# Kernel optimization log

Hardware: AMD Instinct MI355X
Metric: run time of the kernel (lower is better)

Reference implementation:

```python
"""Hybrid YOCO-style decoder trunk: DEPTH pre-norm residual layers.

Layers 0..N_A-1: differential attention (Diff-Transformer) with a shared T5
relative-position bias, followed by a SwiGLU FFN.
After the last A layer (including its FFN) one shared K/V is computed from the
residual stream; layers N_A..DEPTH-1 use stick-breaking attention (no softmax,
no positional encoding, strictly causal) against that single K/V, each with its
own query/output projections, followed by a SwiGLU FFN. Final RMSNorm.

Input  x: (BATCH, SEQ, D_MODEL) float32
Output  : (BATCH, SEQ, D_MODEL)
"""
import math
import jax, jax.numpy as jnp
from jax import lax

D_MODEL = 2048
BATCH = 2
SEQ = 8192
DEPTH = 4

N_A = DEPTH // 2
N_B = DEPTH - N_A
DIFF_HEADS = 16
DIFF_HEAD_DIM = D_MODEL // DIFF_HEADS // 2
DIFF_V_DIM = 2 * DIFF_HEAD_DIM
SB_HEADS = 16
SB_HEAD_DIM = D_MODEL // SB_HEADS
D_FF = -(-8 * D_MODEL // (3 * 256)) * 256
N_BUCKETS = 32
MAX_DISTANCE = 128
Q_BLOCK = 128
RMS_EPS = 1e-5


def rmsnorm(x, g):
    xf = x.astype(jnp.float32)
    y = xf * lax.rsqrt(jnp.mean(xf * xf, axis=-1, keepdims=True) + RMS_EPS)
    return (y * g.astype(jnp.float32)).astype(x.dtype)


def t5_bucket(rel):
    """Causal T5 bucket of distance rel = q_pos - k_pos (>= 0 where used)."""
    max_exact = N_BUCKETS // 2
    n = jnp.maximum(rel, 0)
    nf = jnp.maximum(n, 1).astype(jnp.float32)
    large = max_exact + (jnp.log(nf / max_exact) / math.log(MAX_DISTANCE / max_exact)
                         * (N_BUCKETS - max_exact)).astype(jnp.int32)
    large = jnp.minimum(large, N_BUCKETS - 1)
    return jnp.where(n < max_exact, n, large)


def lambda_init_fn(layer):
    return 0.8 - 0.6 * math.exp(-0.3 * layer)


def diff_attention(h, w_qkv, w_o, lq1, lk1, lq2, lk2, subln_g, rel_bias, lambda_init):
    B, S, _ = h.shape
    H, dh, dv = DIFF_HEADS, DIFF_HEAD_DIM, DIFF_V_DIM
    nb = S // Q_BLOCK
    qkv = h @ w_qkv
    q, k, v = jnp.split(qkv, 3, axis=-1)
    q = q.reshape(B, S, 2 * H, dh).transpose(0, 2, 1, 3) * (dh ** -0.5)
    k = k.reshape(B, S, 2 * H, dh).transpose(0, 2, 1, 3)
    v = v.reshape(B, S, H, dv).transpose(0, 2, 1, 3)
    lam = (jnp.exp(jnp.sum(lq1.astype(jnp.float32) * lk1.astype(jnp.float32)))
           - jnp.exp(jnp.sum(lq2.astype(jnp.float32) * lk2.astype(jnp.float32)))
           + lambda_init)
    k_pos = jnp.arange(S)
    qb = q.reshape(B, 2 * H, nb, Q_BLOCK, dh).transpose(2, 0, 1, 3, 4)

    def block(args):
        qi, i = args
        q_pos = i * Q_BLOCK + jnp.arange(Q_BLOCK)
        rel = q_pos[:, None] - k_pos[None, :]
        bias = jnp.transpose(rel_bias[t5_bucket(rel)], (2, 0, 1)).astype(jnp.float32)
        s = jnp.einsum('bhqd,bhkd->bhqk', qi, k).astype(jnp.float32)
        s = s.reshape(B, H, 2, Q_BLOCK, S) + bias[None, :, None]
        s = jnp.where(rel >= 0, s, -jnp.inf)
        p = jax.nn.softmax(s, axis=-1)
        a = p[:, :, 0] - lam * p[:, :, 1]
        return jnp.einsum('bhqk,bhkd->bhqd', a.astype(v.dtype), v)

    o = lax.map(block, (qb, jnp.arange(nb)))
    o = o.transpose(1, 2, 0, 3, 4).reshape(B, H, S, dv)
    o = rmsnorm(o, subln_g) * (1.0 - lambda_init)
    o = o.transpose(0, 2, 1, 3).reshape(B, S, H * dv)
    return o @ w_o


def shared_kv(h, kv_norm_g, w_kv):
    B, S, _ = h.shape
    kv = rmsnorm(h, kv_norm_g) @ w_kv
    k, v = jnp.split(kv, 2, axis=-1)
    k = k.reshape(B, S, SB_HEADS, SB_HEAD_DIM).transpose(0, 2, 1, 3)
    v = v.reshape(B, S, SB_HEADS, SB_HEAD_DIM).transpose(0, 2, 1, 3)
    return k, v


def stick_breaking(h, w_q, w_o, k, v):
    B, S, _ = h.shape
    H, dh = SB_HEADS, SB_HEAD_DIM
    nb = S // Q_BLOCK
    q = (h @ w_q).reshape(B, S, H, dh).transpose(0, 2, 1, 3) * (dh ** -0.5)
    qb = q.reshape(B, H, nb, Q_BLOCK, dh).transpose(2, 0, 1, 3, 4)
    k_pos = jnp.arange(S)

    def block(args):
        qi, i = args
        q_pos = i * Q_BLOCK + jnp.arange(Q_BLOCK)
        causal = k_pos[None, :] < q_pos[:, None]
        z = jnp.einsum('bhqd,bhkd->bhqk', qi, k).astype(jnp.float32)
        log_not = jnp.where(causal, jax.nn.log_sigmoid(-z), 0.0)
        after = lax.cumsum(log_not, axis=log_not.ndim - 1, reverse=True) - log_not
        a = jnp.where(causal, jnp.exp(jax.nn.log_sigmoid(z) + after), 0.0)
        return jnp.einsum('bhqk,bhkd->bhqd', a.astype(v.dtype), v)

    o = lax.map(block, (qb, jnp.arange(nb)))
    o = o.transpose(1, 0, 3, 2, 4).reshape(B, S, H * dh)
    return o @ w_o


def swiglu(h, w_gate, w_up, w_down):
    return (jax.nn.silu(h @ w_gate) * (h @ w_up)) @ w_down


def setup_inputs(seed: int = 0) -> dict:
    key = jax.random.key(seed)
    ks = jax.random.split(key, 20)
    D, F = D_MODEL, D_FF
    f32 = jnp.float32

    def w(k, shape, fan_in):
        return jax.random.normal(k, shape, f32) * (fan_in ** -0.5)

    def gain(k, shape):
        return 1.0 + 0.02 * jax.random.normal(k, shape, f32)

    return {
        "x": jax.random.normal(ks[0], (BATCH, SEQ, D), f32),
        "rel_bias": 0.5 * jax.random.normal(ks[1], (N_BUCKETS, DIFF_HEADS), f32),
        "attn_norm_g": gain(ks[2], (DEPTH, D)),
        "ffn_norm_g": gain(ks[3], (DEPTH, D)),
        "diff_w_qkv": w(ks[4], (N_A, D, 3 * D), D),
        "diff_w_o": w(ks[5], (N_A, D, D), D),
        "diff_lambda_q1": 0.1 * jax.random.normal(ks[6], (N_A, DIFF_HEAD_DIM), f32),
        "diff_lambda_k1": 0.1 * jax.random.normal(ks[7], (N_A, DIFF_HEAD_DIM), f32),
        "diff_lambda_q2": 0.1 * jax.random.normal(ks[8], (N_A, DIFF_HEAD_DIM), f32),
        "diff_lambda_k2": 0.1 * jax.random.normal(ks[9], (N_A, DIFF_HEAD_DIM), f32),
        "diff_subln_g": gain(ks[10], (N_A, DIFF_V_DIM)),
        "kv_norm_g": gain(ks[11], (D,)),
        "sb_w_kv": w(ks[12], (D, 2 * D), D),
        "sb_w_q": w(ks[13], (N_B, D, D), D),
        "sb_w_o": w(ks[14], (N_B, D, D), D),
        "ffn_w_gate": w(ks[15], (DEPTH, D, F), D),
        "ffn_w_up": w(ks[16], (DEPTH, D, F), D),
        "ffn_w_down": w(ks[17], (DEPTH, F, D), F),
        "final_norm_g": gain(ks[18], (D,)),
    }


def reference(x, rel_bias, attn_norm_g, ffn_norm_g, diff_w_qkv, diff_w_o,
              diff_lambda_q1, diff_lambda_k1, diff_lambda_q2, diff_lambda_k2,
              diff_subln_g, kv_norm_g, sb_w_kv, sb_w_q, sb_w_o,
              ffn_w_gate, ffn_w_up, ffn_w_down, final_norm_g):
    h = x
    k_sh = v_sh = None
    for l in range(DEPTH):
        if l == N_A:
            k_sh, v_sh = shared_kv(h, kv_norm_g, sb_w_kv)
        hn = rmsnorm(h, attn_norm_g[l])
        if l < N_A:
            mix = diff_attention(hn, diff_w_qkv[l], diff_w_o[l],
                                 diff_lambda_q1[l], diff_lambda_k1[l],
                                 diff_lambda_q2[l], diff_lambda_k2[l],
                                 diff_subln_g[l], rel_bias, lambda_init_fn(l))
        else:
            j = l - N_A
            mix = stick_breaking(hn, sb_w_q[j], sb_w_o[j], k_sh, v_sh)
        h = h + mix
        h = h + swiglu(rmsnorm(h, ffn_norm_g[l]), ffn_w_gate[l], ffn_w_up[l], ffn_w_down[l])
    return rmsnorm(h, final_norm_g)
```

## Files before the change

### kernel.hip

```cpp
#include <hip/hip_runtime.h>
#include <hip/hip_cooperative_groups.h>
#include <cstdio>
#include <cstdint>
#include <cmath>
namespace cg = cooperative_groups;
namespace pg8 {
#define PG8_LAS __attribute__((address_space(3)))
typedef unsigned short bf16_t;
typedef short bf16x8 __attribute__((ext_vector_type(8)));
typedef float f32x4 __attribute__((ext_vector_type(4)));
typedef unsigned u32x4 __attribute__((ext_vector_type(4)));
constexpr int BM = 256, BK = 64, HALF = 128, HTB = HALF * BK * 2  , STAGE_BYTES = 8 * HTB, NXCD = 8, WGM = 8;

__host__ __device__ __forceinline__ int lds_byte(int r, int c) { const int st = (r >> 4) * 2 + (c >> 5), rr = r & 15, cc = c & 31, ob = rr * 64 + cc * 2; return st * 1024 + (ob ^ (((ob >> 9) & 1) << 5)); }
__host__ __device__ __forceinline__ void stage_rc(int b, int& R, int& C) { const int st = b / 1024, sb = b % 1024, swz = sb ^ (((sb >> 9) & 1) << 5); R = (st >> 1) * 16 + swz / 64; C = (st & 1) * 32 + (swz % 64) / 2; }
__host__ __device__ __forceinline__ int perm32(int rho) { const int n = rho >> 4, i = rho & 15; return 8 * (i >> 2) + 4 * n + (i & 3); }

struct Unit { int pm, pn; };
struct Gemm { const bf16_t* A; const bf16_t* Bt; int M, N, K; };

struct StaticOrder {
    int nM, nN, nwg, G, c;
    __host__ __device__ void init(int M, int N, int G_, int c_) { nM = M / BM; nN = N / BM; nwg = nM * nN; G = G_; c = c_; }
    __host__ __device__ bool next(int i, Unit& u) const {
// ... 6 lines not shown
    __device__ __forceinline__ void done(const Unit&) const {}
};

__device__ __forceinline__ unsigned cvt_pk_bf16(float lo, float hi) { unsigned r; asm volatile("v_cvt_pk_bf16_f32 %0, %1, %2" : "=v"(r) : "v"(lo), "v"(hi)); return r; }
typedef float f32x2 __attribute__((ext_vector_type(2)));

typedef unsigned u32x2e __attribute__((ext_vector_type(2)));
struct EpiBf16 {
    static constexpr bool PERM = true, AFTER_DRAIN = false;
    bf16_t* O; int ldc; int split_cols; size_t split_stride; float scale0;
    __device__ __forceinline__ void operator()(const f32x4 (&acc)[2][2][4][2], const Unit& u, int wr, int wc, int fr, int fq) const {
        const int row0 = u.pm * BM + wr * 64 + fr; int colt = u.pn * BM; bf16_t* base = O;
        float sc = 1.f; if (split_cols) { const int t = colt / split_cols; base += (size_t)t * split_stride; colt -= t * split_cols; if (t == 0) sc = scale0; }
        const int col0 = colt + wc * 32 + 8 * fq;
#pragma unroll
        for (int ai = 0; ai < 2; ++ai)
#pragma unroll
            for (int m = 0; m < 4; ++m) { bf16_t* rowp = base + (size_t)(row0 + ai * HALF + m * 16) * ldc + col0;
#pragma unroll
                for (int bj = 0; bj < 2; ++bj) { f32x4 v0 = acc[ai][bj][m][0] * sc, v1 = acc[ai][bj][m][1] * sc;
                    u32x4 w; w.x = cvt_pk_bf16(v0[0], v0[1]); w.y = cvt_pk_bf16(v0[2], v0[3]); w.z = cvt_pk_bf16(v1[0], v1[1]); w.w = cvt_pk_bf16(v1[2], v1[3]);
                    *(u32x4*)(rowp + bj * HALF) = w; } }
    }
};
struct EpiRes {
    static constexpr bool PERM = false, AFTER_DRAIN = false;
    const float* base; float* out; int ldc;
    __device__ __forceinline__ void operator()(const f32x4 (&acc)[2][2][4][2], const Unit& u, int wr, int wc, int fr, int fq) const {
        const int col0 = u.pn * BM + wc * 32 + 4 * fq;
#pragma unroll
        for (int ai = 0; ai < 2; ++ai)
#pragma unroll
            for (int m = 0; m < 4; ++m) { const size_t off = (size_t)(u.pm * BM + ai * HALF + wr * 64 + m * 16 + fr) * ldc + col0;
#pragma unroll
                for (int bj = 0; bj < 2; ++bj)
#pragma unroll
                    for (int n = 0; n < 2; ++n) { const f32x4 bs = *(const f32x4*)(base + off + bj * HALF + n * 16); *(f32x4*)(out + off + bj * HALF + n * 16) = bs + acc[ai][bj][m][n]; } }
    }
};
struct EpiSwiGLU {
    static constexpr bool PERM = true, AFTER_DRAIN = false;
    bf16_t* O; int ldc;
    __device__ __forceinline__ static float silu_mul(float g, float u) { return g * u * __builtin_amdgcn_rcpf(1.0f + __builtin_amdgcn_exp2f(-1.4426950408889634f * g)); }
    __device__ __forceinline__ void operator()(const f32x4 (&acc)[2][2][4][2], const Unit& u, int wr, int wc, int fr, int fq) const {
        const int row0 = u.pm * BM + wr * 64 + fr; const int col0 = u.pn * HALF + wc * 32 + 8 * fq;
#pragma unroll
        for (int ai = 0; ai < 2; ++ai)
#pragma unroll
            for (int m = 0; m < 4; ++m) { bf16_t* rowp = O + (size_t)(row0 + ai * HALF + m * 16) * ldc + col0;
                const f32x4 g0 = acc[ai][0][m][0], g1 = acc[ai][0][m][1], u0 = acc[ai][1][m][0], u1 = acc[ai][1][m][1];
                u32x4 w; w.x = cvt_pk_bf16(silu_mul(g0[0], u0[0]), silu_mul(g0[1], u0[1])); w.y = cvt_pk_bf16(silu_mul(g0[2], u0[2]), silu_mul(g0[3], u0[3]));
                w.z = cvt_pk_bf16(silu_mul(g1[0], u1[0]), silu_mul(g1[1], u1[1])); w.w = cvt_pk_bf16(silu_mul(g1[2], u1[2]), silu_mul(g1[3], u1[3]));
                *(u32x4*)rowp = w; }
    }
};

template <class Epi, class Sched, bool ALIGN_EPI = false, bool SP2 = false>
__device__ __forceinline__ void gemm_phase(PG8_LAS unsigned char* lds, const Gemm g, const Sched& S, const Epi& E) {
    int tid_ = threadIdx.x; asm volatile("" : "+v"(tid_));
    const int tid = tid_, wid = __builtin_amdgcn_readfirstlane(tid >> 6), lane = tid & 63, wr = wid >> 2, wc = wid & 3, fr = lane & 15, fq = lane >> 4;
    const int K = g.K, nt = K / BK;
    unsigned voffA[2], voffB[2];
#pragma unroll
    for (int i = 0; i < 2; ++i) { int R, C; stage_rc(tid * 16 + i * 8192, R, C); const int Rb = Epi::PERM ? ((R & ~31) + perm32(R & 31)) : R;
        voffA[i] = (unsigned)(R * K + C) * 2u; voffB[i] = (unsigned)(Rb * K + C) * 2u; }
    const size_t kstep = (size_t)(BK * 2);
    const size_t hstep = (size_t)HALF * K * 2;
    const size_t tstep = 2 * hstep;
    const unsigned ldsw = (unsigned)wid * 1024u;
    const int aoff = lds_byte(wr * 64 + fr, fq * 8), boff = lds_byte(wc * 32 + fr, fq * 8);
#define PG8_SA(b, h) (((b) * 2 + (h)) * HTB)
#define PG8_SB(b, h) ((4 + (b) * 2 + (h)) * HTB)
#define PG8_STAGE(bufoff, gbase, voff) do { _Pragma("unroll") for (int _i = 0; _i < 2; ++_i) \
        __builtin_amdgcn_global_load_lds((const unsigned*)((const char*)(gbase) + (voff)[_i]), (PG8_LAS unsigned*)(lds + (bufoff) + ldsw + _i * 8192), 16, 0, 0); } while (0)
#define PG8_LDA(dst, b, h) do { _Pragma("unroll") for (int m = 0; m < 4; ++m) _Pragma("unroll") for (int k = 0; k < 2; ++k) dst[m][k] = *(const PG8_LAS bf16x8*)(lds + PG8_SA(b, h) + aoff + m * 2048 + k * 1024); } while (0)
#define PG8_LDB(dst, b, h) do { _Pragma("unroll") for (int n = 0; n < 2; ++n) _Pragma("unroll") for (int k = 0; k < 2; ++k) dst[n][k] = *(const PG8_LAS bf16x8*)(lds + PG8_SB(b, h) + boff + n * 2048 + k * 1024); } while (0)
#define PG8_MMA(ai, bj, At, Bt) do { __builtin_amdgcn_s_setprio(1); _Pragma("unroll") for (int m = 0; m < 4; ++m) _Pragma("unroll") for (int n = 0; n < 2; ++n) _Pragma("unroll") for (int k = 0; k < 2; ++k) \
        acc[ai][bj][m][n] = __builtin_amdgcn_mfma_f32_16x16x32_bf16(Bt[n][k], At[m][k], acc[ai][bj][m][n], 0, 0, 0); __builtin_amdgcn_s_setprio(0); } while (0)
#define PG8_WAIT_V(n) asm volatile("s_waitcnt vmcnt(" #n ")" ::: "memory")
#define PG8_WAIT_L(n) asm volatile("s_waitcnt lgkmcnt(" #n ")" ::: "memory")
#define PG8_BAR __builtin_amdgcn_s_barrier()
#define PG8_SCHED __builtin_amdgcn_sched_barrier(0)
    Unit cur, nxt; int ui = 0;
    if (!S.next(0, cur)) return;
    f32x4 acc[2][2][4][2];
#pragma unroll
    for (int a = 0; a < 2; ++a)
#pragma unroll
        for (int b = 0; b < 2; ++b)
#pragma unroll
            for (int m = 0; m < 4; ++m)
#pragma unroll
                for (int n = 0; n < 2; ++n) acc[a][b][m][n] = (f32x4){0.f, 0.f, 0.f, 0.f};
    bf16x8 At[4][2], B0[2][2], B1[2][2];
    const char* cA = (const char*)g.A + (size_t)cur.pm * tstep; const char* cB = (const char*)g.Bt + (size_t)cur.pn * tstep;
    S.a_ready(cur);
    if constexpr (SP2) {
        PG8_STAGE(PG8_SB(0, 0), cB, voffB); PG8_STAGE(PG8_SB(0, 1), cB + hstep, voffB); PG8_STAGE(PG8_SA(0, 0), cA, voffA); PG8_STAGE(PG8_SA(0, 1), cA + hstep, voffA);
        if (wr == 1) PG8_BAR;
        PG8_WAIT_V(2); PG8_BAR;
        PG8_STAGE(PG8_SB(1, 0), cB + kstep, voffB); PG8_STAGE(PG8_SA(1, 0), cA + kstep, voffA); PG8_STAGE(PG8_SB(1, 1), cB + hstep + kstep, voffB);
        PG8_WAIT_V(6); PG8_BAR;
    } else {
        PG8_STAGE(PG8_SB(0, 0), cB, voffB); PG8_STAGE(PG8_SA(0, 0), cA, voffA); PG8_STAGE(PG8_SB(0, 1), cB + hstep, voffB); PG8_STAGE(PG8_SA(0, 1), cA + hstep, voffA);
        if (wr == 1) PG8_BAR;
        PG8_WAIT_V(4); PG8_BAR;
// ... 47 lines not shown
#pragma unroll
                for (int m = 0; m < 4; ++m)
#pragma unroll
                    for (int n = 0; n < 2; ++n) acc[a][b][m][n] = (f32x4){0.f, 0.f, 0.f, 0.f};
        cur = nxt; cA = nA; cB = nB; ++ui;
        if constexpr (ALIGN_EPI) { if (wr == 1) PG8_BAR; }
    }
    PG8_WAIT_V(0);
    if constexpr (!ALIGN_EPI) { if (wr == 0) PG8_BAR; }
    PG8_BAR;
    if constexpr (Epi::AFTER_DRAIN) { E.fused(acc, cur, wr, wc, fr, fq, lds, wid, lane); S.done(cur); }
#undef PG8_SA
#undef PG8_SB
#undef PG8_STAGE
#undef PG8_LDA
#undef PG8_LDB
#undef PG8_MMA
#undef PG8_WAIT_V
#undef PG8_WAIT_L
#undef PG8_BAR
#undef PG8_SCHED
}
}

#define LAS __attribute__((address_space(3)))
typedef unsigned short bf16;
typedef short bf16x8 __attribute__((ext_vector_type(8)));
typedef float f32x4 __attribute__((ext_vector_type(4)));
typedef float f32x16 __attribute__((ext_vector_type(16)));
typedef unsigned u32x4 __attribute__((ext_vector_type(4)));
typedef unsigned u32x2 __attribute__((ext_vector_type(2)));

constexpr int NWAVES = 8, NTHREADS = 512;
constexpr int BATCH = 2, SEQ = 8192, DM = 2048, FF = 5632, MTOK = BATCH * SEQ;
constexpr float RMS_EPS = 1e-5f;
constexpr float LOG2E = 1.4426950408889634f, LN2 = 0.6931471805599453f;
constexpr int LDS_BYTES = 147456;

constexpr size_t MiB = 1u << 20;
constexpr size_t WS_WQKV = 2 * MiB;
constexpr size_t WS_WO   = WS_WQKV + 48 * MiB;
constexpr size_t WS_WKV  = WS_WO + 16 * MiB;
constexpr size_t WS_WSQ  = WS_WKV + 16 * MiB;
constexpr size_t WS_WSO  = WS_WSQ + 16 * MiB;
constexpr size_t WS_WGU  = WS_WSO + 16 * MiB;
constexpr size_t WS_WD   = WS_WGU + 176 * MiB;
constexpr size_t WS_XN   = WS_WD + 88 * MiB;
constexpr size_t WS_BIG  = WS_XN + 64 * MiB;
constexpr size_t WS_KS   = WS_BIG + 192 * MiB;
constexpr size_t WS_VTS  = WS_KS + 64 * MiB;
constexpr size_t WS_END  = WS_VTS + 64 * MiB;

__device__ __forceinline__ int fresh_tid() { int t = threadIdx.x; asm volatile("" : "+v"(t)); return t; }
__device__ __forceinline__ float wave_sum(float v) {
#pragma unroll
    for (int o = 1; o < 64; o <<= 1) v += __shfl_xor(v, o);
    return v;
}
__device__ __forceinline__ unsigned cvtpk(float lo, float hi) { unsigned r; asm volatile("v_cvt_pk_bf16_f32 %0, %1, %2" : "=v"(r) : "v"(lo), "v"(hi)); return r; }
__device__ __forceinline__ float swap32(float v) {
    auto rr = __builtin_amdgcn_permlane32_swap(__float_as_uint(v), __float_as_uint(v), false, false);
    return (threadIdx.x & 32) ? __uint_as_float(rr[0]) : __uint_as_float(rr[1]);
}

__device__ __forceinline__ void transpose_item(const float* W, int K, int N, bf16* WT, int mode, LAS float* scr, int item, int lane) {
    const int nblk = N / 32, kb = item / nblk, nb = item % nblk, k0 = 64 * kb, n0 = 32 * nb;
    int drow = n0;
    if (mode == 1) drow = 256 * (n0 >> 7) + (n0 & 127);
    if (mode == 2) drow = 256 * (n0 >> 7) + 128 + (n0 & 127);
#pragma unroll 8
    for (int i = 0; i < 32; ++i) { const int kk = 2 * i + (lane >> 5); scr[kk * 33 + (lane & 31)] = W[(size_t)(k0 + kk) * N + n0 + (lane & 31)]; }
    asm volatile("s_waitcnt lgkmcnt(0)" ::: "memory");
    const int c = lane & 7;
#pragma unroll
    for (int j = 0; j < 4; ++j) { const int n = (lane >> 3) + 8 * j; const LAS float* s = scr + (8 * c) * 33 + n;
        u32x4 o; o.x = cvtpk(s[0 * 33], s[1 * 33]); o.y = cvtpk(s[2 * 33], s[3 * 33]); o.z = cvtpk(s[4 * 33], s[5 * 33]); o.w = cvtpk(s[6 * 33], s[7 * 33]);
        *(u32x4*)(WT + (size_t)(drow + n) * K + k0 + 8 * c) = o; }
    asm volatile("s_waitcnt lgkmcnt(0)" ::: "memory");
}

__device__ __forceinline__ void norm_rows(const float* src, const float* g1, bf16* d1, const float* g2, bf16* d2, int gw, int ngw) {
    const int lane = fresh_tid() & 63;
    for (int m = gw; m < MTOK; m += ngw) {
        const f32x4* xr = (const f32x4*)(src + (size_t)m * DM) + lane;
        f32x4 v[8]; float s = 0.f;
#pragma unroll
        for (int j = 0; j < 8; ++j) { v[j] = xr[64 * j]; s += (v[j].x * v[j].x + v[j].y * v[j].y) + (v[j].z * v[j].z + v[j].w * v[j].w); }
        const float r = 1.0f / sqrtf(wave_sum(s) * (1.0f / DM) + RMS_EPS);
        u32x2* o1 = (u32x2*)(d1 + (size_t)m * DM) + lane;
#pragma unroll
        for (int j = 0; j < 8; ++j) { const f32x4 g = ((const f32x4*)g1)[lane + 64 * j]; u32x2 w; w.x = cvtpk(v[j].x * r * g.x, v[j].y * r * g.y); w.y = cvtpk(v[j].z * r * g.z, v[j].w * r * g.w); o1[64 * j] = w; }
        if (d2) { u32x2* o2 = (u32x2*)(d2 + (size_t)m * DM) + lane;
#pragma unroll
            for (int j = 0; j < 8; ++j) { const f32x4 g = ((const f32x4*)g2)[lane + 64 * j]; u32x2 w; w.x = cvtpk(v[j].x * r * g.x, v[j].y * r * g.y); w.y = cvtpk(v[j].z * r * g.z, v[j].w * r * g.w); o2[64 * j] = w; } }
    }
}
__device__ __forceinline__ void final_norm(float* io, const float* g1, int gw, int ngw) {
    const int lane = fresh_tid() & 63;
    for (int m = gw; m < MTOK; m += ngw) {
        f32x4* xr = (f32x4*)(io + (size_t)m * DM) + lane;
        f32x4 v[8]; float s = 0.f;
#pragma unroll
        for (int j = 0; j < 8; ++j) { v[j] = xr[64 * j]; s += (v[j].x * v[j].x + v[j].y * v[j].y) + (v[j].z * v[j].z + v[j].w * v[j].w); }
        const float r = 1.0f / sqrtf(wave_sum(s) * (1.0f / DM) + RMS_EPS);
#pragma unroll
        for (int j = 0; j < 8; ++j) { const f32x4 g = ((const f32x4*)g1)[lane + 64 * j]; xr[64 * j] = v[j] * r * g; }
    }
}

__device__ __forceinline__ int kperm(int r) { return (r & 0x13) | ((r & 4) << 1) | ((r & 8) >> 1); }
__device__ __forceinline__ int crow(int r, int hi) { return (r & 3) + 8 * (r >> 2) + 4 * hi; }

namespace dattn {
constexpr int KROW = 144, KT_BYTES = 64 * KROW, VT_BYTES = 128 * KROW, STAGE = 2 * KT_BYTES + VT_BYTES;
constexpr int LUT_OFF = 2 * STAGE;
constexpr int NUNITS = BATCH * 16 * 64;

__device__ __forceinline__ void unit(int b, int h, int qb, const bf16* __restrict__ Q, const bf16* __restrict__ K, const bf16* __restrict__ VT, bf16* __restrict__ O,
                                     LAS unsigned char* lds, float lam, const float* __restrict__ subg, float outscale) {
    int tid_ = threadIdx.x; asm volatile("" : "+v"(tid_));
    const int tid = tid_, lane = tid & 63, r32 = lane & 31, hi = lane >> 5;
    const int wid = __builtin_amdgcn_readfirstlane(tid >> 6), c = wid & 1, rg = wid >> 1;
    const int Q0 = qb * 128, qw = Q0 + 32 * rg, q = qw + r32;
    const int NT = Q0 / 64 + 2;
    const size_t tok0 = (size_t)b * SEQ;
    const LAS float* lut = (const LAS float*)(lds + LUT_OFF);
    bf16x8 qf[4];
    { const bf16* qp = Q + (tok0 + q) * DM + (2 * h + c) * 64 + 8 * hi;
#pragma unroll
      for (int ks = 0; ks < 4; ++ks) qf[ks] = *(const bf16x8*)(qp + 16 * ks); }
    const bf16* kg[2]; const bf16* vg[2]; int kl[2], vl[2];
#pragma unroll
    for (int i = 0; i < 2; ++i) {
        const int ck = tid + 512 * i, key = ck >> 4, part = ck & 15;
        kg[i] = K + (tok0 + key) * DM + (2 * h) * 64 + part * 8; kl[i] = (part >> 3) * KT_BYTES + key * KROW + (part & 7) * 16;
        const int d = ck >> 3, pv = ck & 7;
        vg[i] = VT + (size_t)(h * 128 + d) * MTOK + tok0 + pv * 8; vl[i] = 2 * KT_BYTES + d * KROW + pv * 16;
    }
    u32x4 kreg[2], vreg[2];
#define DA_LOAD(t) do { _Pragma("unroll") for (int i = 0; i < 2; ++i) { kreg[i] = *(const u32x4*)(kg[i] + (size_t)(t) * 64 * DM); vreg[i] = *(const u32x4*)(vg[i] + (t) * 64); } } while (0)
#define DA_STORE(st) do { _Pragma("unroll") for (int i = 0; i < 2; ++i) { *(LAS u32x4*)(lds + (st) * STAGE + kl[i]) = kreg[i]; *(LAS u32x4*)(lds + (st) * STAGE + vl[i]) = vreg[i]; } } while (0)
    f32x16 o[4];
#pragma unroll
    for (int i = 0; i < 4; ++i) o[i] = f32x16{};
    float m = -INFINITY, l = 0.f;
    DA_LOAD(0); DA_STORE(0);
    __syncthreads();
    const int koff = c * KT_BYTES + kperm(r32) * KROW + hi * 16;
    const int voff = 2 * KT_BYTES + r32 * KROW + hi * 16;
    for (int t = 0; t < NT; ++t) {
        const int k0 = 64 * t;
        if (t + 1 < NT) DA_LOAD(t + 1);
        if (k0 <= qw + 31) {
            const LAS unsigned char* st = lds + (t & 1) * STAGE;
            f32x16 p[2];
#pragma unroll
            for (int kb = 0; kb < 2; ++kb) {
                p[kb] = f32x16{};
#pragma unroll
                for (int ks = 0; ks < 4; ++ks) { const bf16x8 kf = *(const LAS bf16x8*)(st + koff + kb * 32 * KROW + ks * 32); p[kb] = __builtin_amdgcn_mfma_f32_32x32x16_bf16(kf, qf[ks], p[kb], 0, 0, 0); }
            }
            if (qw - (k0 + 63) < 128) {
#pragma unroll
                for (int kb = 0; kb < 2; ++kb)
#pragma unroll
                    for (int r = 0; r < 16; ++r) { const int key = k0 + 32 * kb + 16 * (r >> 3) + 8 * hi + (r & 7); const int rel = q - key;
                        const float bv = lut[rel < 0 ? 0 : (rel > 127 ? 127 : rel)]; p[kb][r] = rel < 0 ? -INFINITY : p[kb][r] + bv; }
            }
            float mx = p[0][0];
#pragma unroll
            for (int r = 1; r < 16; ++r) mx = fmaxf(mx, p[0][r]);
#pragma unroll
            for (int r = 0; r < 16; ++r) mx = fmaxf(mx, p[1][r]);
            mx = fmaxf(mx, swap32(mx));
            const float mnew = fmaxf(m, mx);
            if (__any(mnew > m)) {
                const float alpha = __builtin_amdgcn_exp2f(m - mnew);
#pragma unroll
                for (int i = 0; i < 4; ++i) o[i] *= alpha;
                l *= alpha; m = mnew;
            }
            float ls = 0.f;
#pragma unroll
            for (int kb = 0; kb < 2; ++kb)
#pragma unroll
                for (int r = 0; r < 16; ++r) { p[kb][r] = __builtin_amdgcn_exp2f(p[kb][r] - m); ls += p[kb][r]; }
            l += ls;
            bf16x8 pf[2][2];
#pragma unroll
            for (int kb = 0; kb < 2; ++kb)
#pragma unroll
                for (int s = 0; s < 2; ++s) { u32x4 w; w.x = cvtpk(p[kb][8 * s + 0], p[kb][8 * s + 1]); w.y = cvtpk(p[kb][8 * s + 2], p[kb][8 * s + 3]);
                    w.z = cvtpk(p[kb][8 * s + 4], p[kb][8 * s + 5]); w.w = cvtpk(p[kb][8 * s + 6], p[kb][8 * s + 7]); pf[kb][s] = __builtin_bit_cast(bf16x8, w); }
#pragma unroll
            for (int db = 0; db < 4; ++db)
#pragma unroll
                for (int kb = 0; kb < 2; ++kb)
#pragma unroll
                    for (int s = 0; s < 2; ++s) { const bf16x8 vf = *(const LAS bf16x8*)(st + voff + db * 32 * KROW + kb * 64 + s * 32); o[db] = __builtin_amdgcn_mfma_f32_32x32x16_bf16(vf, pf[kb][s], o[db], 0, 0, 0); }
        }
        if (t + 1 < NT) DA_STORE((t + 1) & 1);
        __syncthreads();
    }
#undef DA_LOAD
#undef DA_STORE
    l += swap32(l);
    const float inv = 1.0f / l;
    LAS float* comb = (LAS float*)lds;
    if (c == 1) {
#pragma unroll
        for (int db = 0; db < 4; ++db)
#pragma unroll
            for (int r = 0; r < 16; ++r) comb[((rg * 4 + db) * 16 + r) * 64 + lane] = o[db][r] * inv;
    }
    __syncthreads();
    if (c == 0) {
        float ss = 0.f;
#pragma unroll
        for (int db = 0; db < 4; ++db)
#pragma unroll
            for (int r = 0; r < 16; ++r) { const float y = o[db][r] * inv - lam * comb[((rg * 4 + db) * 16 + r) * 64 + lane]; o[db][r] = y; ss += y * y; }
        ss += swap32(ss);
        const float rs = outscale / sqrtf(ss * (1.0f / 128.0f) + RMS_EPS);
        bf16* op = O + (tok0 + q) * DM + h * 128 + 4 * hi;
#pragma unroll
        for (int db = 0; db < 4; ++db)
#pragma unroll
            for (int j = 0; j < 4; ++j) { const f32x4 g = *(const f32x4*)(subg + 32 * db + 8 * j + 4 * hi);
                u32x2 w; w.x = cvtpk(o[db][4 * j + 0] * rs * g.x, o[db][4 * j + 1] * rs * g.y); w.y = cvtpk(o[db][4 * j + 2] * rs * g.z, o[db][4 * j + 3] * rs * g.w);
                *(u32x2*)(op + 32 * db + 8 * j) = w; }
    }
    __syncthreads();
}
}

namespace sbattn {
constexpr int NUNITS = BATCH * 16 * 256;
__device__ __forceinline__ void unit(int b, int h, int qblk, const bf16* __restrict__ Q, const bf16* __restrict__ K, const bf16* __restrict__ VT, bf16* __restrict__ O) {
    int tid_ = threadIdx.x; asm volatile("" : "+v"(tid_));
    const int lane = tid_ & 63, r32 = lane & 31, hi = lane >> 5;
    const size_t tok0 = (size_t)b * SEQ;
    const int q = qblk * 32 + r32;
    bf16x8 qf[8];
    { const bf16* qp = Q + (tok0 + q) * DM + h * 128 + 8 * hi;
#pragma unroll
      for (int ks = 0; ks < 8; ++ks) qf[ks] = *(const bf16x8*)(qp + 16 * ks); }
    f32x16 o[4];
#pragma unroll
    for (int i = 0; i < 4; ++i) o[i] = f32x16{};
    float carry = 0.f;
    const bf16* kbase = K + (tok0 + kperm(r32)) * DM + h * 128 + 8 * hi;
    const bf16* vbase = VT + (size_t)(h * 128 + r32) * MTOK + tok0 + 8 * hi;
    for (int kt = qblk; kt >= 0; --kt) {
        const int k0 = kt * 32;
        f32x16 z = f32x16{};
        { const bf16* kp = kbase + (size_t)k0 * DM;
          bf16x8 kf[8];
#pragma unroll
          for (int ks = 0; ks < 8; ++ks) kf[ks] = *(const bf16x8*)(kp + 16 * ks);
#pragma unroll
          for (int ks = 0; ks < 8; ++ks) z = __builtin_amdgcn_mfma_f32_32x32x16_bf16(kf[ks], qf[ks], z, 0, 0, 0); }
        bf16x8 vf[4][2];
#pragma unroll
        for (int db = 0; db < 4; ++db)
#pragma unroll
            for (int s = 0; s < 2; ++s) vf[db][s] = *(const bf16x8*)(vbase + (size_t)(32 * db) * MTOK + k0 + 16 * s);
        float L[16], lz[16];
        float A0 = 0.f, A1 = 0.f;
#pragma unroll
        for (int r = 0; r < 16; ++r) {
            const int key = k0 + 16 * (r >> 3) + 8 * hi + (r & 7);
            const float zz = z[r];
            const float sp = fmaxf(zz, 0.f) + LN2 * __builtin_amdgcn_logf(1.0f + __builtin_amdgcn_exp2f(-LOG2E * fabsf(zz)));
            const bool valid = key < q;
            L[r] = valid ? -sp : 0.f;
            lz[r] = valid ? (zz - sp) : -INFINITY;
            if (r < 8) A0 += L[r]; else A1 += L[r];
        }
        const float B0 = swap32(A0), B1 = swap32(A1);
        const float base0 = hi ? (B1 + A1) : (B0 + A1 + B1);
        const float base1 = hi ? 0.f : B1;
        float a[16];
        { float run = base0 + carry;
#pragma unroll
          for (int i = 7; i >= 0; --i) { a[i] = __builtin_amdgcn_exp2f(LOG2E * (lz[i] + run)); run += L[i]; }
          run = base1 + carry;
#pragma unroll
          for (int i = 15; i >= 8; --i) { a[i] = __builtin_amdgcn_exp2f(LOG2E * (lz[i] + run)); run += L[i]; } }
        carry += (A0 + A1) + (B0 + B1);
        bf16x8 pf[2];
#pragma unroll
        for (int s = 0; s < 2; ++s) { u32x4 w; w.x = cvtpk(a[8 * s + 0], a[8 * s + 1]); w.y = cvtpk(a[8 * s + 2], a[8 * s + 3]); w.z = cvtpk(a[8 * s + 4], a[8 * s + 5]); w.w = cvtpk(a[8 * s + 6], a[8 * s + 7]); pf[s] = __builtin_bit_cast(bf16x8, w); }
#pragma unroll
        for (int db = 0; db < 4; ++db)
#pragma unroll
            for (int s = 0; s < 2; ++s) o[db] = __builtin_amdgcn_mfma_f32_32x32x16_bf16(vf[db][s], pf[s], o[db], 0, 0, 0);
        if (__all(carry < -105.0f)) break;
    }
    bf16* op = O + (tok0 + q) * DM + h * 128 + 4 * hi;
#pragma unroll
    for (int db = 0; db < 4; ++db)
#pragma unroll
        for (int j = 0; j < 4; ++j) { u32x2 w; w.x = cvtpk(o[db][4 * j + 0], o[db][4 * j + 1]); w.y = cvtpk(o[db][4 * j + 2], o[db][4 * j + 3]); *(u32x2*)(op + 32 * db + 8 * j) = w; }
}
}

struct Args {
    const float* x; const float* rel_bias; const float* attn_g; const float* ffn_g; const float* w_qkv; const float* w_o;
    const float* lq1; const float* lk1; const float* lq2; const float* lk2; const float* subln_g; const float* kv_g;
    const float* w_kv; const float* w_sq; const float* w_so; const float* w_gate; const float* w_up; const float* w_down; const float* final_g;
    float* out; unsigned char* ws;
};

__global__ void __launch_bounds__(NTHREADS, 2) yoco_fwd(Args a) {
    extern __shared__ __attribute__((aligned(16))) unsigned char lds_raw[];
    cg::grid_group grid = cg::this_grid();
    LAS unsigned char* lds = (LAS unsigned char*)lds_raw;
    const int wave = __builtin_amdgcn_readfirstlane(threadIdx.x >> 6);
    const int G = gridDim.x, bx = blockIdx.x;
    const int gw = bx * NWAVES + wave, ngw = G * NWAVES;
    unsigned char* ws = a.ws;
    bf16* Wqkv_t = (bf16*)(ws + WS_WQKV); bf16* Wo_t = (bf16*)(ws + WS_WO); bf16* Wkv_t = (bf16*)(ws + WS_WKV); bf16* Wsq_t = (bf16*)(ws + WS_WSQ); bf16* Wso_t = (bf16*)(ws + WS_WSO);
    bf16* Wgu_t = (bf16*)(ws + WS_WGU); bf16* Wd_t = (bf16*)(ws + WS_WD);
    bf16* XN = (bf16*)(ws + WS_XN); bf16* QB = (bf16*)(ws + WS_BIG); bf16* KB = QB + (size_t)MTOK * DM; bf16* VTB = KB + (size_t)MTOK * DM; bf16* MID = QB; bf16* XNKV = KB;
    bf16* KS = (bf16*)(ws + WS_KS); bf16* VTS = (bf16*)(ws + WS_VTS);

    {
        LAS float* scr = (LAS float*)(lds + wave * 16384);
        const int lane = fresh_tid() & 63;
        constexpr int I_QKV = 32 * 192, I_SQ = 32 * 64, I_KV = 32 * 128, I_G = 32 * 176, I_D = 88 * 64;
        constexpr int NITEMS = 2 * I_QKV + 2 * I_SQ + I_KV + 4 * I_SQ + 4 * (2 * I_G + I_D);
        for (int it = gw; it < NITEMS; it += ngw) {
            int r = it;
            if (r < 2 * I_QKV) { const int l = r / I_QKV; transpose_item(a.w_qkv + (size_t)l * DM * 6144, DM, 6144, Wqkv_t + (size_t)l * 6144 * DM, 0, scr, r % I_QKV, lane); continue; } r -= 2 * I_QKV;
            if (r < 2 * I_SQ) { const int l = r / I_SQ; transpose_item(a.w_o + (size_t)l * DM * DM, DM, DM, Wo_t + (size_t)l * DM * DM, 0, scr, r % I_SQ, lane); continue; } r -= 2 * I_SQ;
            if (r < I_KV) { transpose_item(a.w_kv, DM, 4096, Wkv_t, 0, scr, r, lane); continue; } r -= I_KV;
            if (r < 2 * I_SQ) { const int l = r / I_SQ; transpose_item(a.w_sq + (size_t)l * DM * DM, DM, DM, Wsq_t + (size_t)l * DM * DM, 0, scr, r % I_SQ, lane); continue; } r -= 2 * I_SQ;
            if (r < 2 * I_SQ) { const int l = r / I_SQ; transpose_item(a.w_so + (size_t)l * DM * DM, DM, DM, Wso_t + (size_t)l * DM * DM, 0, scr, r % I_SQ, lane); continue; } r -= 2 * I_SQ;
            if (r < 4 * I_G) { const int l = r / I_G; transpose_item(a.w_gate + (size_t)l * DM * FF, DM, FF, Wgu_t + (size_t)l * 2 * FF * DM, 1, scr, r % I_G, lane); continue; } r -= 4 * I_G;
            if (r < 4 * I_G) { const int l = r / I_G; transpose_item(a.w_up + (size_t)l * DM * FF, DM, FF, Wgu_t + (size_t)l * 2 * FF * DM, 2, scr, r % I_G, lane); continue; } r -= 4 * I_G;
            { const int l = r / I_D; transpose_item(a.w_down + (size_t)l * FF * DM, FF, DM, Wd_t + (size_t)l * DM * FF, 0, scr, r % I_D, lane); }
        }
        norm_rows(a.x, a.attn_g, XN, nullptr, nullptr, gw, ngw);
    }
    grid.sync();

    for (int l = 0; l < 4; ++l) {
        const bool diff = l < 2;
        const float* hsrc = (l == 0) ? a.x : a.out;
        if (l > 0) {
            if (l == 2) norm_rows(a.out, a.attn_g + l * DM, XN, a.kv_g, XNKV, gw, ngw);
            else norm_rows(a.out, a.attn_g + l * DM, XN, nullptr, nullptr, gw, ngw);
            grid.sync();
        }
        {
            pg8::Gemm g{XN, diff ? Wqkv_t + (size_t)l * 6144 * DM : Wsq_t + (size_t)(l - 2) * DM * DM, MTOK, diff ? 4096 : 2048, DM};
            pg8::StaticOrder S; S.init(g.M, g.N, G, bx);
            pg8::EpiBf16 E{QB, DM, 2048, (size_t)MTOK * DM, diff ? 0.125f * LOG2E : 0.08838834764831845f};
            pg8::gemm_phase<pg8::EpiBf16, pg8::StaticOrder, true, true>(lds, g, S, E);
        }
        if (diff || l == 2) {
            pg8::Gemm g{diff ? Wqkv_t + (size_t)l * 6144 * DM + (size_t)4096 * DM : Wkv_t + (size_t)2048 * DM, diff ? XN : XNKV, DM, MTOK, DM};
            pg8::StaticOrder S; S.init(g.M, g.N, G, bx);
            pg8::EpiBf16 E{diff ? VTB : VTS, MTOK, 0, 0, 1.f};
            pg8::gemm_phase<pg8::EpiBf16, pg8::StaticOrder, true, true>(lds, g, S, E);
        }
        if (l == 2) {
            pg8::Gemm g{XNKV, Wkv_t, MTOK, DM, DM};
            pg8::StaticOrder S; S.init(g.M, g.N, G, bx);
            pg8::EpiBf16 E{KS, DM, 0, 0, 1.f};
            pg8::gemm_phase<pg8::EpiBf16, pg8::StaticOrder, true, true>(lds, g, S, E);
        }
        grid.sync();
        if (diff) {
            const float lam_init = (l == 0) ? 0.2f : 0.35550906759f;
            float lam;
            const int tid = fresh_tid(), lane = tid & 63;
            { const float p1 = a.lq1[l * 64 + lane] * a.lk1[l * 64 + lane], p2 = a.lq2[l * 64 + lane] * a.lk2[l * 64 + lane];
              lam = expf(wave_sum(p1)) - expf(wave_sum(p2)) + lam_init; }
            int curh = -1;
            for (int i = 0;; ++i) {
                const int pos = i * G + ((i & 1) ? (G - 1 - bx) : bx);
                if (pos >= dattn::NUNITS) break;
                const int qb = 63 - pos / 32, bh = pos % 32, b = bh >> 4, h = bh & 15;
                if (h != curh) {
                    if (tid < 128) { const int n = tid; int bucket;
                        if (n < 16) bucket = n; else { int lg = 16 + (int)(logf((float)n / 16.0f) / 2.0794415416798357f * 16.0f); bucket = lg < 31 ? lg : 31; }
                        ((LAS float*)(lds + dattn::LUT_OFF))[n] = (a.rel_bias[bucket * 16 + h] - a.rel_bias[31 * 16 + h]) * LOG2E; }
                    curh = h;
                    __syncthreads();
                }
                dattn::unit(b, h, qb, QB, KB, VTB, XN, lds, lam, a.subln_g + l * 128, 1.0f - lam_init);
            }
        } else {
            for (int u = gw; u < sbattn::NUNITS; u += ngw) {
                const int bh = u >> 8, qblk = u & 255;
                sbattn::unit(bh >> 4, bh & 15, qblk, QB, KS, VTS, XN);
            }
        }
        grid.sync();
        {
            pg8::Gemm g{XN, diff ? Wo_t + (size_t)l * DM * DM : Wso_t + (size_t)(l - 2) * DM * DM, MTOK, DM, DM};
            pg8::StaticOrder S; S.init(g.M, g.N, G, bx);
            pg8::EpiRes E{hsrc, a.out, DM};
            pg8::gemm_phase<pg8::EpiRes, pg8::StaticOrder, true, true>(lds, g, S, E);
        }
        grid.sync();
        norm_rows(a.out, a.ffn_g + l * DM, XN, nullptr, nullptr, gw, ngw);
        grid.sync();
        {
            pg8::Gemm g{XN, Wgu_t + (size_t)l * 2 * FF * DM, MTOK, 2 * FF, DM};
            pg8::StaticOrder S; S.init(g.M, g.N, G, bx);
            pg8::EpiSwiGLU E{MID, FF};
            pg8::gemm_phase<pg8::EpiSwiGLU, pg8::StaticOrder, true, true>(lds, g, S, E);
        }
        grid.sync();
        {
            pg8::Gemm g{MID, Wd_t + (size_t)l * DM * FF, MTOK, DM, FF};
            pg8::StaticOrder S; S.init(g.M, g.N, G, bx);
            pg8::EpiRes E{a.out, a.out, DM};
            pg8::gemm_phase<pg8::EpiRes, pg8::StaticOrder, true, true>(lds, g, S, E);
        }
        grid.sync();
    }
    final_norm(a.out, a.final_g, gw, ngw);
}

extern "C" void kernel_launch(void* const* d_in, const int* in_sizes, int n_in, void* d_out, int out_size, void* d_ws, size_t ws_size, hipStream_t stream) {
    static int grid = 0;
    if (grid == 0) {
        if (n_in != 19 || ws_size < WS_END) { fprintf(stderr, "kernel_launch: unexpected inputs (%d) or workspace (%zu < %zu)\n", n_in, ws_size, (size_t)WS_END); grid = -1; return; }
        int dev = 0, cus = 0, per_cu = 0;
        hipGetDevice(&dev); hipDeviceGetAttribute(&cus, hipDeviceAttributeMultiprocessorCount, dev);
        hipFuncSetAttribute((const void*)yoco_fwd, hipFuncAttributeMaxDynamicSharedMemorySize, LDS_BYTES);
        hipOccupancyMaxActiveBlocksPerMultiprocessor(&per_cu, (const void*)yoco_fwd, NTHREADS, LDS_BYTES);
        (void)hipGetLastError();
        if (per_cu < 1) per_cu = 1;
        grid = cus * per_cu;
    }
    if (grid < 0) return;
    Args a{};
// ... 9 lines not shown
```

Baseline: 9.603 ms.

## Pipeline diff-attention with async LDS DMA, wave-group PV split, and blocked V layout

The differential-attention inner loop now loads K and V tiles into a 4-stage swizzled LDS ring with global_load_lds DMA instead of register staging, using one barrier per iteration. The PV matmul is split between two wave groups, one of which lags a tile behind to overlap with QK. The online-softmax rescale is skipped unless the max grows by more than 8, and causal masking is folded into the bias LUT. The V-transpose GEMM epilogue writes a new 64-token blocked layout, which both attention kernels read for contiguous DMA. wave_sum is switched to ds_swizzle plus permlane32_swap. The deeper pipeline costs more LDS and more complex scheduling, and the lazy rescale lets exponentials grow up to 2^8 before renormalising.

```diff
diff --git a/kernel.hip b/kernel.hip
--- a/kernel.hip
+++ b/kernel.hip
@@ -82,6 +82,22 @@
                 u32x4 w; w.x = cvt_pk_bf16(silu_mul(g0[0], u0[0]), silu_mul(g0[1], u0[1])); w.y = cvt_pk_bf16(silu_mul(g0[2], u0[2]), silu_mul(g0[3], u0[3]));
                 w.z = cvt_pk_bf16(silu_mul(g1[0], u1[0]), silu_mul(g1[1], u1[1])); w.w = cvt_pk_bf16(silu_mul(g1[2], u1[2]), silu_mul(g1[3], u1[3]));
                 *(u32x4*)rowp = w; }
+    }
+};
+
+struct EpiVT {
+    static constexpr bool PERM = true, AFTER_DRAIN = false;
+    bf16_t* O;
+    __device__ __forceinline__ void operator()(const f32x4 (&acc)[2][2][4][2], const Unit& u, int wr, int wc, int fr, int fq) const {
+        const int row0 = u.pm * BM + wr * 64 + fr; const int col0 = u.pn * BM + wc * 32 + 8 * fq;
+#pragma unroll
+        for (int ai = 0; ai < 2; ++ai)
+#pragma unroll
+            for (int m = 0; m < 4; ++m) { const int ch = row0 + ai * HALF + m * 16;
+#pragma unroll
+                for (int bj = 0; bj < 2; ++bj) { const int col = col0 + bj * HALF; const f32x4 v0 = acc[ai][bj][m][0], v1 = acc[ai][bj][m][1];
+                    u32x4 w; w.x = cvt_pk_bf16(v0[0], v0[1]); w.y = cvt_pk_bf16(v0[2], v0[3]); w.z = cvt_pk_bf16(v1[0], v1[1]); w.w = cvt_pk_bf16(v1[2], v1[3]);
+                    *(u32x4*)(O + ((size_t)(col >> 6) * 2048 + ch) * 64 + (col & 63)) = w; } }
     }
 };
 
@@ -235,10 +251,11 @@
 constexpr size_t WS_END  = WS_VTS + 64 * MiB;
 
 __device__ __forceinline__ int fresh_tid() { int t = threadIdx.x; asm volatile("" : "+v"(t)); return t; }
+#define SWZ_XOR(v, k) __int_as_float(__builtin_amdgcn_ds_swizzle(__float_as_int(v), ((k) << 10) | 0x1f))
 __device__ __forceinline__ float wave_sum(float v) {
-#pragma unroll
-    for (int o = 1; o < 64; o <<= 1) v += __shfl_xor(v, o);
-    return v;
+    v += SWZ_XOR(v, 1); v += SWZ_XOR(v, 2); v += SWZ_XOR(v, 4); v += SWZ_XOR(v, 8); v += SWZ_XOR(v, 16);
+    auto rr = __builtin_amdgcn_permlane32_swap(__float_as_uint(v), __float_as_uint(v), false, false);
+    return __uint_as_float(rr[0]) + __uint_as_float(rr[1]);
 }
 __device__ __forceinline__ unsigned cvtpk(float lo, float hi) { unsigned r; asm volatile("v_cvt_pk_bf16_f32 %0, %1, %2" : "=v"(r) : "v"(lo), "v"(hi)); return r; }
 __device__ __forceinline__ float swap32(float v) {
@@ -295,9 +312,10 @@
 __device__ __forceinline__ int crow(int r, int hi) { return (r & 3) + 8 * (r >> 2) + 4 * hi; }
 
 namespace dattn {
-constexpr int KROW = 144, KT_BYTES = 64 * KROW, VT_BYTES = 128 * KROW, STAGE = 2 * KT_BYTES + VT_BYTES;
-constexpr int LUT_OFF = 2 * STAGE;
+constexpr int NS = 4, STAGE = 32768, KSUB = 8192, VOFF = 16384;
+constexpr int LUT_OFF = NS * STAGE;
 constexpr int NUNITS = BATCH * 16 * 64;
+#define DA_WAITV(n) asm volatile("s_waitcnt vmcnt(" #n ")" ::: "memory")
 
 __device__ __forceinline__ void unit(int b, int h, int qb, const bf16* __restrict__ Q, const bf16* __restrict__ K, const bf16* __restrict__ VT, bf16* __restrict__ O,
                                      LAS unsigned char* lds, float lam, const float* __restrict__ subg, float outscale) {
@@ -312,43 +330,67 @@
     { const bf16* qp = Q + (tok0 + q) * DM + (2 * h + c) * 64 + 8 * hi;
 #pragma unroll
       for (int ks = 0; ks < 4; ++ks) qf[ks] = *(const bf16x8*)(qp + 16 * ks); }
-    const bf16* kg[2]; const bf16* vg[2]; int kl[2], vl[2];
-#pragma unroll
-    for (int i = 0; i < 2; ++i) {
-        const int ck = tid + 512 * i, key = ck >> 4, part = ck & 15;
-        kg[i] = K + (tok0 + key) * DM + (2 * h) * 64 + part * 8; kl[i] = (part >> 3) * KT_BYTES + key * KROW + (part & 7) * 16;
-        const int d = ck >> 3, pv = ck & 7;
-        vg[i] = VT + (size_t)(h * 128 + d) * MTOK + tok0 + pv * 8; vl[i] = 2 * KT_BYTES + d * KROW + pv * 16;
-    }
-    u32x4 kreg[2], vreg[2];
-#define DA_LOAD(t) do { _Pragma("unroll") for (int i = 0; i < 2; ++i) { kreg[i] = *(const u32x4*)(kg[i] + (size_t)(t) * 64 * DM); vreg[i] = *(const u32x4*)(vg[i] + (t) * 64); } } while (0)
-#define DA_STORE(st) do { _Pragma("unroll") for (int i = 0; i < 2; ++i) { *(LAS u32x4*)(lds + (st) * STAGE + kl[i]) = kreg[i]; *(LAS u32x4*)(lds + (st) * STAGE + vl[i]) = vreg[i]; } } while (0)
+    const int drow = 8 * wid + (lane >> 3), dch = (lane & 7) ^ ((drow >> 1) & 7);
+    const int kgo = drow * DM + dch * 8, vgo = drow * 64 + dch * 8;
+    const bf16* kgb = K + tok0 * DM + (2 * h) * 64;
+    const bf16* vgb = VT + ((size_t)(b * 128) * 2048 + h * 128) * 64;
+    const int dpiece = wid * 1024;
+#define DA_DMA(t, st) do { const bf16* kb_ = kgb + (size_t)(t) * 64 * DM + kgo; const bf16* vb_ = vgb + (size_t)(t) * 2048 * 64 + vgo; LAS unsigned char* l_ = lds + (st) * STAGE + dpiece; \
+        __builtin_amdgcn_global_load_lds((const unsigned*)kb_, (LAS unsigned*)l_, 16, 0, 0); \
+        __builtin_amdgcn_global_load_lds((const unsigned*)(kb_ + 64), (LAS unsigned*)(l_ + KSUB), 16, 0, 0); \
+        __builtin_amdgcn_global_load_lds((const unsigned*)vb_, (LAS unsigned*)(l_ + VOFF), 16, 0, 0); \
+        __builtin_amdgcn_global_load_lds((const unsigned*)(vb_ + 64 * 64), (LAS unsigned*)(l_ + VOFF + 8192), 16, 0, 0); } while (0)
+    DA_DMA(0, 0); DA_DMA(1, 1);
+#pragma unroll
+    for (int ks = 0; ks < 4; ++ks) asm volatile("" : "+v"(qf[ks]));
     f32x16 o[4];
 #pragma unroll
     for (int i = 0; i < 4; ++i) o[i] = f32x16{};
     float m = -INFINITY, l = 0.f;
-    DA_LOAD(0); DA_STORE(0);
-    __syncthreads();
-    const int koff = c * KT_BYTES + kperm(r32) * KROW + hi * 16;
-    const int voff = 2 * KT_BYTES + r32 * KROW + hi * 16;
-    for (int t = 0; t < NT; ++t) {
+    int koffk[4], voffj[4];
+    { const int kr = kperm(r32), swk = (kr >> 1) & 7, swv = (r32 >> 1) & 7;
+#pragma unroll
+      for (int i = 0; i < 4; ++i) { koffk[i] = c * KSUB + kr * 128 + (((2 * i + hi) ^ swk) << 4); voffj[i] = VOFF + r32 * 128 + (((2 * i + hi) ^ swv) << 4); } }
+    const int grp = wid >> 2;
+    bf16x8 pf[4];
+#define DA_PV(tt) do { const LAS unsigned char* sv_ = lds + ((tt) & 3) * STAGE; bf16x8 va[8], vb[4], vc[4]; \
+        _Pragma("unroll") for (int i = 0; i < 8; ++i) va[i] = *(const LAS bf16x8*)(sv_ + voffj[i >> 2] + (i & 3) * 4096); \
+        _Pragma("unroll") for (int db = 0; db < 4; ++db) vb[db] = *(const LAS bf16x8*)(sv_ + voffj[2] + db * 4096); \
+        __builtin_amdgcn_sched_barrier(0); \
+        _Pragma("unroll") for (int db = 0; db < 4; ++db) o[db] = __builtin_amdgcn_mfma_f32_32x32x16_bf16(va[db], pf[0], o[db], 0, 0, 0); \
+        __builtin_amdgcn_sched_barrier(0); \
+        _Pragma("unroll") for (int db = 0; db < 4; ++db) vc[db] = *(const LAS bf16x8*)(sv_ + voffj[3] + db * 4096); \
+        __builtin_amdgcn_sched_barrier(0); \
+        _Pragma("unroll") for (int db = 0; db < 4; ++db) o[db] = __builtin_amdgcn_mfma_f32_32x32x16_bf16(va[4 + db], pf[1], o[db], 0, 0, 0); \
+        _Pragma("unroll") for (int db = 0; db < 4; ++db) o[db] = __builtin_amdgcn_mfma_f32_32x32x16_bf16(vb[db], pf[2], o[db], 0, 0, 0); \
+        _Pragma("unroll") for (int db = 0; db < 4; ++db) o[db] = __builtin_amdgcn_mfma_f32_32x32x16_bf16(vc[db], pf[3], o[db], 0, 0, 0); \
+        __builtin_amdgcn_sched_barrier(0); } while (0)
+    for (int t = 0; t <= NT; ++t) {
         const int k0 = 64 * t;
-        if (t + 1 < NT) DA_LOAD(t + 1);
-        if (k0 <= qw + 31) {
-            const LAS unsigned char* st = lds + (t & 1) * STAGE;
+        DA_WAITV(4);
+        __builtin_amdgcn_s_barrier();
+        { int tn = t + 2; tn = tn < NT ? tn : NT - 1; DA_DMA(tn, (t + 2) & 3); }
+        if (grp == 1 && t >= 1 && k0 - 64 <= qw + 31) DA_PV(t - 1);
+        if (t < NT && k0 <= qw + 31) {
+            const LAS unsigned char* st = lds + (t & 3) * STAGE;
             f32x16 p[2];
-#pragma unroll
-            for (int kb = 0; kb < 2; ++kb) {
-                p[kb] = f32x16{};
-#pragma unroll
-                for (int ks = 0; ks < 4; ++ks) { const bf16x8 kf = *(const LAS bf16x8*)(st + koff + kb * 32 * KROW + ks * 32); p[kb] = __builtin_amdgcn_mfma_f32_32x32x16_bf16(kf, qf[ks], p[kb], 0, 0, 0); }
+            {
+                bf16x8 kf[8];
+#pragma unroll
+                for (int i = 0; i < 8; ++i) kf[i] = *(const LAS bf16x8*)(st + koffk[i & 3] + (i >> 2) * 4096);
+                __builtin_amdgcn_sched_barrier(0);
+                p[0] = __builtin_amdgcn_mfma_f32_32x32x16_bf16(kf[0], qf[0], f32x16{}, 0, 0, 0);
+                p[1] = __builtin_amdgcn_mfma_f32_32x32x16_bf16(kf[4], qf[0], f32x16{}, 0, 0, 0);
+#pragma unroll
+                for (int ks = 1; ks < 4; ++ks) { p[0] = __builtin_amdgcn_mfma_f32_32x32x16_bf16(kf[ks], qf[ks], p[0], 0, 0, 0); p[1] = __builtin_amdgcn_mfma_f32_32x32x16_bf16(kf[4 + ks], qf[ks], p[1], 0, 0, 0); }
+                __builtin_amdgcn_sched_barrier(0);
             }
             if (qw - (k0 + 63) < 128) {
 #pragma unroll
                 for (int kb = 0; kb < 2; ++kb)
 #pragma unroll
                     for (int r = 0; r < 16; ++r) { const int key = k0 + 32 * kb + 16 * (r >> 3) + 8 * hi + (r & 7); const int rel = q - key;
-                        const float bv = lut[rel < 0 ? 0 : (rel > 127 ? 127 : rel)]; p[kb][r] = rel < 0 ? -INFINITY : p[kb][r] + bv; }
+                        p[kb][r] += lut[min(max(rel + 1, 0), 128)]; }
             }
             float mx = p[0][0];
 #pragma unroll
@@ -356,8 +398,8 @@
 #pragma unroll
             for (int r = 0; r < 16; ++r) mx = fmaxf(mx, p[1][r]);
             mx = fmaxf(mx, swap32(mx));
-            const float mnew = fmaxf(m, mx);
-            if (__any(mnew > m)) {
+            if (__any(mx > m + 8.0f)) {
+                const float mnew = fmaxf(m, mx);
                 const float alpha = __builtin_amdgcn_exp2f(m - mnew);
 #pragma unroll
                 for (int i = 0; i < 4; ++i) o[i] *= alpha;
@@ -369,24 +411,19 @@
 #pragma unroll
                 for (int r = 0; r < 16; ++r) { p[kb][r] = __builtin_amdgcn_exp2f(p[kb][r] - m); ls += p[kb][r]; }
             l += ls;
-            bf16x8 pf[2][2];
 #pragma unroll
             for (int kb = 0; kb < 2; ++kb)
 #pragma unroll
                 for (int s = 0; s < 2; ++s) { u32x4 w; w.x = cvtpk(p[kb][8 * s + 0], p[kb][8 * s + 1]); w.y = cvtpk(p[kb][8 * s + 2], p[kb][8 * s + 3]);
-                    w.z = cvtpk(p[kb][8 * s + 4], p[kb][8 * s + 5]); w.w = cvtpk(p[kb][8 * s + 6], p[kb][8 * s + 7]); pf[kb][s] = __builtin_bit_cast(bf16x8, w); }
-#pragma unroll
-            for (int db = 0; db < 4; ++db)
-#pragma unroll
-                for (int kb = 0; kb < 2; ++kb)
-#pragma unroll
-                    for (int s = 0; s < 2; ++s) { const bf16x8 vf = *(const LAS bf16x8*)(st + voff + db * 32 * KROW + kb * 64 + s * 32); o[db] = __builtin_amdgcn_mfma_f32_32x32x16_bf16(vf, pf[kb][s], o[db], 0, 0, 0); }
-        }
-        if (t + 1 < NT) DA_STORE((t + 1) & 1);
-        __syncthreads();
-    }
-#undef DA_LOAD
-#undef DA_STORE
+                    w.z = cvtpk(p[kb][8 * s + 4], p[kb][8 * s + 5]); w.w = cvtpk(p[kb][8 * s + 6], p[kb][8 * s + 7]); pf[kb * 2 + s] = __builtin_bit_cast(bf16x8, w); }
+            __builtin_amdgcn_sched_barrier(0);
+            if (grp == 0) DA_PV(t);
+        }
+    }
+#undef DA_PV
+#undef DA_DMA
+    DA_WAITV(0);
+    __syncthreads();
     l += swap32(l);
     const float inv = 1.0f / l;
     LAS float* comb = (LAS float*)lds;
@@ -427,13 +464,15 @@
     bf16x8 qf[8];
     { const bf16* qp = Q + (tok0 + q) * DM + h * 128 + 8 * hi;
 #pragma unroll
-      for (int ks = 0; ks < 8; ++ks) qf[ks] = *(const bf16x8*)(qp + 16 * ks); }
+      for (int ks = 0; ks < 8; ++ks) qf[ks] = *(const bf16x8*)(qp + 16 * ks);
+#pragma unroll
+      for (int ks = 0; ks < 8; ++ks) asm volatile("" : "+v"(qf[ks])); }
     f32x16 o[4];
 #pragma unroll
     for (int i = 0; i < 4; ++i) o[i] = f32x16{};
     float carry = 0.f;
     const bf16* kbase = K + (tok0 + kperm(r32)) * DM + h * 128 + 8 * hi;
-    const bf16* vbase = VT + (size_t)(h * 128 + r32) * MTOK + tok0 + 8 * hi;
+    const bf16* vbase = VT + ((size_t)(b * 128) * 2048 + h * 128 + r32) * 64 + 8 * hi;
     for (int kt = qblk; kt >= 0; --kt) {
         const int k0 = kt * 32;
         f32x16 z = f32x16{};
@@ -447,7 +486,7 @@
 #pragma unroll
         for (int db = 0; db < 4; ++db)
 #pragma unroll
-            for (int s = 0; s < 2; ++s) vf[db][s] = *(const bf16x8*)(vbase + (size_t)(32 * db) * MTOK + k0 + 16 * s);
+            for (int s = 0; s < 2; ++s) vf[db][s] = *(const bf16x8*)(vbase + ((size_t)(k0 >> 6) * 2048 + 32 * db) * 64 + (k0 & 63) + 16 * s);
         float L[16], lz[16];
         float A0 = 0.f, A1 = 0.f;
 #pragma unroll
@@ -545,8 +584,8 @@
         if (diff || l == 2) {
             pg8::Gemm g{diff ? Wqkv_t + (size_t)l * 6144 * DM + (size_t)4096 * DM : Wkv_t + (size_t)2048 * DM, diff ? XN : XNKV, DM, MTOK, DM};
             pg8::StaticOrder S; S.init(g.M, g.N, G, bx);
-            pg8::EpiBf16 E{diff ? VTB : VTS, MTOK, 0, 0, 1.f};
-            pg8::gemm_phase<pg8::EpiBf16, pg8::StaticOrder, true, true>(lds, g, S, E);
+            pg8::EpiVT E{diff ? VTB : VTS};
+            pg8::gemm_phase<pg8::EpiVT, pg8::StaticOrder, true, true>(lds, g, S, E);
         }
         if (l == 2) {
             pg8::Gemm g{XNKV, Wkv_t, MTOK, DM, DM};
@@ -567,9 +606,11 @@
                 if (pos >= dattn::NUNITS) break;
                 const int qb = 63 - pos / 32, bh = pos % 32, b = bh >> 4, h = bh & 15;
                 if (h != curh) {
-                    if (tid < 128) { const int n = tid; int bucket;
-                        if (n < 16) bucket = n; else { int lg = 16 + (int)(logf((float)n / 16.0f) / 2.0794415416798357f * 16.0f); bucket = lg < 31 ? lg : 31; }
-                        ((LAS float*)(lds + dattn::LUT_OFF))[n] = (a.rel_bias[bucket * 16 + h] - a.rel_bias[31 * 16 + h]) * LOG2E; }
+                    const int tl = fresh_tid();
+                    if (tl < 129) { const int n = tl - 1; int bucket;
+                        if (n < 16) bucket = n < 0 ? 0 : n; else { int lg = 16 + (int)(logf((float)n / 16.0f) / 2.0794415416798357f * 16.0f); bucket = lg < 31 ? lg : 31; }
+                        const float v = (a.rel_bias[bucket * 16 + h] - a.rel_bias[31 * 16 + h]) * LOG2E;
+                        ((LAS float*)(lds + dattn::LUT_OFF))[tl] = (n < 0) ? -INFINITY : v; }
                     curh = h;
                     __syncthreads();
                 }
```

After: 9.086 ms. 5.4% less time.
